# Optimization experiments

Measured on AMD Instinct MI355X. Metric: run time of the kernel, lower is better.

Reference implementation:

```python
"""Hybrid bidirectional encoder layer (Hymba-style parallel head groups), applied with shared weights to two request batches.

Per layer (sandwich RMSNorm around each sub-layer):
  h = RMSNorm(x)
  [p | q | k | v] = h @ w_in                      (one combined input projection)
  pool group : multi-scale centred mean pooling (windows 2,4,8,16 on 4 channel groups) minus token,
               per-group linear map, per-channel scale
  attn group : 12 heads, partial rotary (first quarter of head dims, theta 5e5), each head evaluates
               three centred dilated windows (128,1),(512,4),(2048,16) with stride-gathered keys;
               the three outputs are merged weighted by their softmax denominators (LongNet)
  x = x + RMSNorm(concat(RMSNorm(pool), RMSNorm(attn)) @ w_out)
  h = RMSNorm(x); u = DWConv3(h @ w_up); x = x + RMSNorm((gelu(u_gate) * u_val) @ w_down)

Inputs : x_prompt (BATCH, SEQ, D_MODEL), x_sample (DEC_BATCH, DEC_SEQ, D_MODEL), per-layer weights.
Outputs: (y_prompt (BATCH, SEQ, D_MODEL), y_sample (DEC_BATCH, DEC_SEQ, D_MODEL)).
"""
import jax, jax.numpy as jnp
from jax import lax

D_MODEL = 1024
BATCH = 8
SEQ = 2048
DEPTH = 1
DEC_BATCH = 2
DEC_SEQ = 16384

MIX_WIDTH = D_MODEL
POOL_WIDTH = MIX_WIDTH // 4
POOL_WINDOWS = (2, 4, 8, 16)
POOL_GROUPS = len(POOL_WINDOWS)
POOL_GROUP_DIM = POOL_WIDTH // POOL_GROUPS
ATTN_WIDTH = MIX_WIDTH - POOL_WIDTH
HEAD_DIM = 64
N_HEADS = ATTN_WIDTH // HEAD_DIM
DILATED_PATTERNS = ((128, 1), (512, 4), (2048, 16))
BAND_BLOCK = max(w // (2 * d) for w, d in DILATED_PATTERNS)
ROPE_THETA = 500000.0
ROPE_DIM = HEAD_DIM // 4
D_FF = 2816
CONV_WIDTH = 3
EPS = 1e-6
IN_WIDTH = POOL_WIDTH + 3 * ATTN_WIDTH


def rmsnorm(x, g):
    xf = x.astype(jnp.float32)
    y = xf * lax.rsqrt(jnp.mean(xf * xf, axis=-1, keepdims=True) + EPS)
    return (y * g.astype(jnp.float32)).astype(x.dtype)


def partial_rope(t, positions):
    inv_freq = ROPE_THETA ** (-jnp.arange(0, ROPE_DIM, 2, dtype=jnp.float32) / ROPE_DIM)
    ang = positions[:, None] * inv_freq[None, :]
    ang = jnp.concatenate([ang, ang], axis=-1)[None, :, None, :]
    cos, sin = jnp.cos(ang), jnp.sin(ang)
    tr, tp = t[..., :ROPE_DIM], t[..., ROPE_DIM:]
    half = ROPE_DIM // 2
    rot = jnp.concatenate([-tr[..., half:], tr[..., :half]], axis=-1)
    return jnp.concatenate([tr * cos + rot * sin, tp], axis=-1)


def pool_mixer(p, pool_w, pool_scale):
    B, S, _ = p.shape
    pg = p.astype(jnp.float32).reshape(B, S, POOL_GROUPS, POOL_GROUP_DIM)
    cs = jnp.concatenate([jnp.zeros_like(pg[:, :1]), jnp.cumsum(pg, axis=1)], axis=1)
    idx = jnp.arange(S)
    outs = []
    for g, w in enumerate(POOL_WINDOWS):
        lo = jnp.clip(idx - w // 2, 0, S)
        hi = jnp.clip(idx + w // 2, 0, S)
        total = cs[:, hi, g] - cs[:, lo, g]
        mean = total / (hi - lo).astype(jnp.float32)[None, :, None]
        outs.append(mean - pg[:, :, g])
    pooled = jnp.stack(outs, axis=2)
    mixed = jnp.einsum('bsgc,gce->bsge', pooled, pool_w.astype(jnp.float32))
    return mixed.reshape(B, S, POOL_WIDTH) * pool_scale.astype(jnp.float32)


def dilated_band_attention(q, k, v, dilation, radius):
    B, S, H, E = q.shape
    L = S // dilation

    def split(t):
        return t.reshape(B, L, dilation, H, E).transpose(0, 2, 3, 1, 4)

    qs, ks, vs = split(q), split(k), split(v)
    nb = -(-L // BAND_BLOCK)
    Lp = nb * BAND_BLOCK
    pad = Lp - L
    qs = jnp.pad(qs, ((0, 0), (0, 0), (0, 0), (0, pad), (0, 0)))
    kpad = ((0, 0), (0, 0), (0, 0), (BAND_BLOCK, pad + BAND_BLOCK), (0, 0))
    ks, vs = jnp.pad(ks, kpad), jnp.pad(vs, kpad)
    qb = qs.reshape(B, dilation, H, nb, BAND_BLOCK, E)

    def neighbours(t):
        tb = t.reshape(B, dilation, H, nb + 2, BAND_BLOCK, E)
        return jnp.concatenate([tb[:, :, :, :-2], tb[:, :, :, 1:-1], tb[:, :, :, 2:]], axis=-2)

    kb, vb = neighbours(ks), neighbours(vs)
    scores = jnp.einsum('bdhnqe,bdhnke->bdhnqk', qb, kb) * (E ** -0.5)
    blk = jnp.arange(nb)[:, None, None]
    qpos = blk * BAND_BLOCK + jnp.arange(BAND_BLOCK)[None, :, None]
    kpos = (blk - 1) * BAND_BLOCK + jnp.arange(3 * BAND_BLOCK)[None, None, :]
    valid = (jnp.abs(qpos - kpos) <= radius) & (kpos >= 0) & (kpos < L)
    scores = jnp.where(valid, scores, -jnp.inf)
    lse = jax.nn.logsumexp(scores, axis=-1)
    probs = jnp.exp(scores - lse[..., None])
    out = jnp.einsum('bdhnqk,bdhnke->bdhnqe', probs, vb)
    out = out.reshape(B, dilation, H, Lp, E)[:, :, :, :L].transpose(0, 3, 1, 2, 4).reshape(B, S, H, E)
    lse = lse.reshape(B, dilation, H, Lp)[..., :L].transpose(0, 3, 1, 2).reshape(B, S, H)
    return out, lse


def dilated_mixture_attention(q, k, v):
    outs, lses = [], []
    for window, dilation in DILATED_PATTERNS:
        o, l = dilated_band_attention(q, k, v, dilation, window // (2 * dilation))
        outs.append(o)
        lses.append(l)
    wts = jax.nn.softmax(jnp.stack(lses, axis=-1), axis=-1)
    return jnp.einsum('bshp,pbshe->bshe', wts, jnp.stack(outs, axis=0))


def encoder_layer(x, g_mix_pre, g_mix_post, w_in, pool_w, pool_scale, g_pool_out, g_attn_out,
                  w_out, g_ffn_pre, g_ffn_post, w_up, conv_w, conv_b, w_down):
    B, S, _ = x.shape
    h = rmsnorm(x, g_mix_pre)
    proj = h @ w_in
    p_in = proj[..., :POOL_WIDTH]
    q = proj[..., POOL_WIDTH:POOL_WIDTH + ATTN_WIDTH]
    k = proj[..., POOL_WIDTH + ATTN_WIDTH:POOL_WIDTH + 2 * ATTN_WIDTH]
    v = proj[..., POOL_WIDTH + 2 * ATTN_WIDTH:]
    pool_out = pool_mixer(p_in, pool_w, pool_scale)
    pos = jnp.arange(S, dtype=jnp.float32)
    q = partial_rope(q.astype(jnp.float32).reshape(B, S, N_HEADS, HEAD_DIM), pos)
    k = partial_rope(k.astype(jnp.float32).reshape(B, S, N_HEADS, HEAD_DIM), pos)
    v = v.astype(jnp.float32).reshape(B, S, N_HEADS, HEAD_DIM)
    attn_out = dilated_mixture_attention(q, k, v).reshape(B, S, ATTN_WIDTH)
    mixed = jnp.concatenate([rmsnorm(pool_out, g_pool_out), rmsnorm(attn_out, g_attn_out)],
                            axis=-1).astype(x.dtype)
    x = x + rmsnorm(mixed @ w_out, g_mix_post)
    h = rmsnorm(x, g_ffn_pre)
    u = h @ w_up
    half = CONV_WIDTH // 2
    up = jnp.pad(u, ((0, 0), (half, half), (0, 0)))
    uc = conv_b
    for j in range(CONV_WIDTH):
        uc = uc + up[:, j:j + S] * conv_w[j]
    gate, val = uc[..., :D_FF], uc[..., D_FF:]
    act = jax.nn.gelu(gate, approximate=False) * val
    x = x + rmsnorm(act @ w_down, g_ffn_post)
    return x


def setup_inputs(seed: int = 0) -> dict:
    key = jax.random.key(seed)
    ks = jax.random.split(key, 16)
    f32 = jnp.float32

    def nrm(k, shape, scale):
        return jax.random.normal(k, shape, f32) * scale

    def gain(k, shape):
        return 1.0 + 0.02 * jax.random.normal(k, shape, f32)

    return {
        "x_prompt": jax.random.normal(ks[0], (BATCH, SEQ, D_MODEL), f32),
        "x_sample": jax.random.normal(ks[1], (DEC_BATCH, DEC_SEQ, D_MODEL), f32),
        "g_mix_pre": gain(ks[2], (DEPTH, D_MODEL)),
        "g_mix_post": gain(ks[3], (DEPTH, D_MODEL)),
        "w_in": nrm(ks[4], (DEPTH, D_MODEL, IN_WIDTH), D_MODEL ** -0.5),
        "pool_w": nrm(ks[5], (DEPTH, POOL_GROUPS, POOL_GROUP_DIM, POOL_GROUP_DIM), POOL_GROUP_DIM ** -0.5),
        "pool_scale": gain(ks[6], (DEPTH, POOL_WIDTH)),
        "g_pool_out": gain(ks[7], (DEPTH, POOL_WIDTH)),
        "g_attn_out": gain(ks[8], (DEPTH, ATTN_WIDTH)),
        "w_out": nrm(ks[9], (DEPTH, MIX_WIDTH, D_MODEL), MIX_WIDTH ** -0.5),
        "g_ffn_pre": gain(ks[10], (DEPTH, D_MODEL)),
        "g_ffn_post": gain(ks[11], (DEPTH, D_MODEL)),
        "w_up": nrm(ks[12], (DEPTH, D_MODEL, 2 * D_FF), D_MODEL ** -0.5),
        "conv_w": nrm(ks[13], (DEPTH, CONV_WIDTH, 2 * D_FF), CONV_WIDTH ** -0.5),
        "conv_b": nrm(ks[14], (DEPTH, 2 * D_FF), 0.02),
        "w_down": nrm(ks[15], (DEPTH, D_FF, D_MODEL), D_FF ** -0.5),
    }


def reference(x_prompt, x_sample, g_mix_pre, g_mix_post, w_in, pool_w, pool_scale, g_pool_out,
              g_attn_out, w_out, g_ffn_pre, g_ffn_post, w_up, conv_w, conv_b, w_down):
    def run(x):
        for l in range(DEPTH):
            x = encoder_layer(x, g_mix_pre[l], g_mix_post[l], w_in[l], pool_w[l], pool_scale[l],
                              g_pool_out[l], g_attn_out[l], w_out[l], g_ffn_pre[l], g_ffn_post[l],
                              w_up[l], conv_w[l], conv_b[l], w_down[l])
        return x

    y_prompt = run(x_prompt)
    y_sample = run(x_sample)
    return (y_prompt, y_sample)
```

## Files before the change

### kernel.hip

```cpp
#include <hip/hip_runtime.h>
#include <hip/hip_cooperative_groups.h>
#include <cstdio>
#include <cstdint>
namespace cg = cooperative_groups;

#ifndef USE_CG_SYNC
#define USE_CG_SYNC 0
#endif

namespace pg8 {
#define PG8_LAS __attribute__((address_space(3)))
typedef unsigned short bf16_t;
typedef short bf16x8 __attribute__((ext_vector_type(8)));
typedef float f32x4 __attribute__((ext_vector_type(4)));
typedef unsigned u32x4 __attribute__((ext_vector_type(4)));
constexpr int BM = 256, BK = 64, HALF = 128, HTB = HALF * BK * 2, STAGE_BYTES = 8 * HTB, NXCD = 8, WGM = 8;

__host__ __device__ __forceinline__ int lds_byte(int r, int c) { const int st = (r >> 4) * 2 + (c >> 5), rr = r & 15, cc = c & 31, ob = rr * 64 + cc * 2; return st * 1024 + (ob ^ (((ob >> 9) & 1) << 5)); }
__host__ __device__ __forceinline__ void stage_rc(int b, int& R, int& C) { const int st = b / 1024, sb = b % 1024, swz = sb ^ (((sb >> 9) & 1) << 5); R = (st >> 1) * 16 + swz / 64; C = (st & 1) * 32 + (swz % 64) / 2; }
__host__ __device__ __forceinline__ int perm32(int rho) { const int n = rho >> 4, i = rho & 15; return 8 * (i >> 2) + 4 * n + (i & 3); }

constexpr int MTOK = 49152, NTOKP = 16384;
constexpr float C2 = 0.125f * 1.4426950408889634f;
struct Unit { int pm, pn; };
// ... 250 lines not shown
        const char* nA = has_next ? (const char*)g.A + (long)Epi::row0(nxt.pm) * rstep : cA; const char* nB = has_next ? (const char*)g.Bt + (size_t)nxt.pn * tstep : cB;
        for (int t = 0; t < nt; t += 2) {
            const bool last = (t == nt - 2);
            const char* a1 = cA + (size_t)(t + 1) * kstep;
            const char* a2 = last ? nA : cA + (size_t)(t + 2) * kstep; const char* b2 = last ? nB : cB + (size_t)(t + 2) * kstep;
            const char* a3 = a2 + kstep; const char* b3 = b2 + kstep;
            if (last && has_next) S.a_ready(nxt);
            if constexpr (Epi::MIDK_T > 0) { if (t == Epi::MIDK_T) E.midk(acc, cur, wr, fr); }
            if constexpr (SP2) {
            PG8_LDB(B0, 0, 0); PG8_LDB(B1, 0, 1); PG8_SCHED; PG8_LDA(At, 0, 0); PG8_STAGE(PG8_SA(1, 1), a1 + hstep, voffA);
            PG8_WAIT_V(8); PG8_WAIT_L(0); PG8_BAR; PG8_MMA(0, 0, At, B0); PG8_MMA(0, 1, At, B1); PG8_BAR; PG8_SCHED;
            PG8_LDA(At, 0, 1); PG8_STAGE(PG8_SB(0, 0), b2, voffB); PG8_STAGE(PG8_SB(0, 1), b2 + hstep, voffB); PG8_STAGE(PG8_SA(0, 0), a2, voffA);
            PG8_WAIT_V(8); PG8_WAIT_L(0); PG8_BAR; PG8_MMA(1, 0, At, B0); PG8_MMA(1, 1, At, B1); PG8_BAR; PG8_SCHED;
            PG8_LDB(B0, 1, 0); PG8_LDB(B1, 1, 1); PG8_SCHED; PG8_LDA(At, 1, 0); PG8_STAGE(PG8_SA(0, 1), a2 + hstep, voffA);
            PG8_WAIT_V(8); PG8_WAIT_L(0); PG8_BAR; PG8_MMA(0, 0, At, B0); PG8_MMA(0, 1, At, B1); PG8_BAR; PG8_SCHED;
            PG8_LDA(At, 1, 1); PG8_STAGE(PG8_SB(1, 0), b3, voffB); PG8_STAGE(PG8_SB(1, 1), b3 + hstep, voffB); PG8_STAGE(PG8_SA(1, 0), a3, voffA);
            PG8_WAIT_V(8); PG8_WAIT_L(0); PG8_BAR; PG8_MMA(1, 0, At, B0); PG8_MMA(1, 1, At, B1); PG8_BAR; PG8_SCHED;
            } else {
            PG8_LDB(B0, 0, 0); PG8_SCHED; PG8_LDA(At, 0, 0); PG8_STAGE(PG8_SA(1, 1), a1 + hstep, voffA);
            PG8_WAIT_L(8); PG8_BAR; PG8_WAIT_L(0); PG8_MMA(0, 0, At, B0); PG8_BAR; PG8_SCHED;
            PG8_LDB(B1, 0, 1); PG8_STAGE(PG8_SB(0, 0), b2, voffB);
            PG8_BAR; PG8_WAIT_L(0); PG8_MMA(0, 1, At, B1); PG8_BAR;
            PG8_LDA(At, 0, 1); PG8_STAGE(PG8_SA(0, 0), a2, voffA);
            PG8_BAR; PG8_WAIT_L(0); PG8_MMA(1, 0, At, B0); PG8_BAR; PG8_SCHED;
            PG8_STAGE(PG8_SB(0, 1), b2 + hstep, voffB);
            PG8_WAIT_V(6); PG8_BAR; PG8_MMA(1, 1, At, B1); PG8_BAR;
            PG8_LDB(B0, 1, 0); PG8_SCHED; PG8_LDA(At, 1, 0); PG8_STAGE(PG8_SA(0, 1), a2 + hstep, voffA);
            PG8_WAIT_L(8); PG8_BAR; PG8_WAIT_L(0); PG8_MMA(0, 0, At, B0); PG8_BAR; PG8_SCHED;
            PG8_LDB(B1, 1, 1); PG8_STAGE(PG8_SB(1, 0), b3, voffB);
            PG8_BAR; PG8_WAIT_L(0); PG8_MMA(0, 1, At, B1); PG8_BAR;
            PG8_LDA(At, 1, 1); PG8_STAGE(PG8_SA(1, 0), a3, voffA);
            PG8_BAR; PG8_WAIT_L(0); PG8_MMA(1, 0, At, B0); PG8_BAR; PG8_SCHED;
            PG8_STAGE(PG8_SB(1, 1), b3 + hstep, voffB);
            PG8_WAIT_V(6); PG8_BAR; PG8_MMA(1, 1, At, B1); PG8_BAR;
            }
        }
        if constexpr (ALIGN_EPI) { if (wr == 0) PG8_BAR; }
        if constexpr (!Epi::AFTER_DRAIN) { if constexpr (Epi::NEEDS_LDS) E.run(acc, cur, wr, wc, lds + 132096); else E(acc, cur, wr, wc, fr, fq); S.done(cur); }
        if (!has_next) break;
#pragma unroll
        for (int a = 0; a < 2; ++a)
#pragma unroll
            for (int b = 0; b < 2; ++b)
#pragma unroll
                for (int m = 0; m < 4; ++m)
#pragma unroll
                    for (int n = 0; n < 2; ++n) acc[a][b][m][n] = (f32x4){0.f, 0.f, 0.f, 0.f};
        cur = nxt; cA = nA; cB = nB; ++ui;
        if constexpr (ALIGN_EPI) { if (wr == 1) PG8_BAR; }
    }
    PG8_WAIT_V(0);
    if constexpr (!ALIGN_EPI) { if (wr == 0) PG8_BAR; }
    PG8_BAR;
#undef PG8_SA
#undef PG8_SB
#undef PG8_STAGE
#undef PG8_LDA
#undef PG8_LDB
#undef PG8_MMA
#undef PG8_WAIT_V
#undef PG8_WAIT_L
#undef PG8_BAR
#undef PG8_SCHED
}
}

constexpr int NWAVES = 8, NTHR = 512;
constexpr int DM = 1024, M = 49152, NTP = 16384, SP = 2048, SS = 16384;
constexpr int NIN = 2560, DFF = 2816, NUP = 5632, NH = 12, HD = 64, PW = 256;
constexpr float EPS = 1e-6f;

constexpr size_t MiB = 1u << 20;
constexpr size_t WS_CTL = 0, CTL_ZERO_BYTES = 65536;
constexpr size_t WS_ROPE = 1 * MiB;
constexpr size_t WS_WIN = 2 * MiB, WS_WOUT = 8 * MiB, WS_WUP = 10 * MiB, WS_WDN = 21 * MiB;
constexpr size_t WS_SSQ = 27 * MiB;
constexpr size_t WS_RS1 = 30 * MiB, WS_RS2 = 31 * MiB;
constexpr size_t WS_H = 32 * MiB;
constexpr size_t WS_P = 128 * MiB, WS_Q = 152 * MiB, WS_K = 224 * MiB, WS_V = 296 * MiB, WS_Y = 128 * MiB;
constexpr size_t WS_X1 = 392 * MiB;
constexpr size_t WS_ACT = 128 * MiB, WS_Z = 32 * MiB, WS_END = 489 * MiB;
constexpr int CW_BAR = 4096;

constexpr int RING_BYTES = 131072, LDSCTL_OFF = RING_BYTES, MISC_OFF = LDSCTL_OFF + 320, LDS_BYTES = 147456;

#define GAS __attribute__((address_space(1)))
#define LAS __attribute__((address_space(3)))
typedef unsigned short bf16;
typedef unsigned v4u __attribute__((ext_vector_type(4)));
typedef unsigned v2u __attribute__((ext_vector_type(2)));
typedef float f32x4 __attribute__((ext_vector_type(4)));
#define LDS_WAIT() asm volatile("s_waitcnt lgkmcnt(0)" ::: "memory")

__device__ __forceinline__ unsigned f2bf(float f) { unsigned u = __builtin_bit_cast(unsigned, f); return (u + 0x7fffu + ((u >> 16) & 1u)) >> 16; }
__device__ __forceinline__ unsigned pk2(float lo, float hi) { return f2bf(lo) | (f2bf(hi) << 16); }
__device__ __forceinline__ float bflo(unsigned w) { return __builtin_bit_cast(float, w << 16); }
__device__ __forceinline__ float bfhi(unsigned w) { return __builtin_bit_cast(float, w & 0xffff0000u); }

#define XB_TMO      128
#define XB_XCNT(j)  (256  + 64 * (j))
#define XB_XSUB(j)  (1280 + 64 * (j))
#define XB_XGEN(j)  (2304 + 64 * (j))
#define XB_TOP      3328
#define XB_TOPGEN   3392
#define XCD_BAR_WORDS 3456
#define XB_SPIN_CAP (1u << 18)
__device__ __forceinline__ unsigned xb_ld(unsigned* p)              { return __hip_atomic_load(p, __ATOMIC_RELAXED, __HIP_MEMORY_SCOPE_AGENT); }
__device__ __forceinline__ unsigned xb_add(unsigned* p, unsigned v) { return __hip_atomic_fetch_add(p, v, __ATOMIC_RELAXED, __HIP_MEMORY_SCOPE_AGENT); }
__device__ __forceinline__ unsigned xb_xcc_id() { return (unsigned)__builtin_amdgcn_s_getreg((3 << 11) | 20) & 0xFu; }
#define XB_SPIN(cond, bar) do { unsigned _sp = 0; while (cond) { __builtin_amdgcn_s_sleep(1); \
    if ((++_sp & 255u) == 0u) { if (xb_ld(&(bar)[XB_TMO])) break; if (_sp > XB_SPIN_CAP) { atomicAdd(&(bar)[XB_TMO], 1u); break; } } } } while (0)
struct XcdBarrier { unsigned* bar; unsigned x; volatile LAS unsigned* st; };
__device__ __forceinline__ XcdBarrier xcd_barrier_post(unsigned* bar, volatile LAS unsigned* st) {
    XcdBarrier b; b.bar = bar; b.x = xb_xcc_id(); b.st = st;
    if (threadIdx.x == 0) (void)xb_add(&bar[XB_XCNT(b.x)], 1u);
    return b;
}
__device__ __forceinline__ void xcd_barrier_complete(unsigned* bar, unsigned x, unsigned& nloc, unsigned& nx) {
    const unsigned G = gridDim.x * gridDim.y * gridDim.z;
    unsigned sum, cnt, mine, sp = 0u;
    for (;;) {
        sum = 0u; cnt = 0u; mine = 0u;
#pragma unroll
        for (unsigned j = 0; j < 16; ++j) { const unsigned c = xb_ld(&bar[XB_XCNT(j)]); sum += c; cnt += (c > 0u) ? 1u : 0u; mine = (j == x) ? c : mine; }
        if (sum == G) break;
        __builtin_amdgcn_s_sleep(1);
        if ((++sp & 255u) == 0u) { if (xb_ld(&bar[XB_TMO])) break; if (sp > XB_SPIN_CAP) { atomicAdd(&bar[XB_TMO], 1u); break; } }
    }
    nloc = mine > 0u ? mine : 1u; nx = cnt > 0u ? cnt : 1u;
}
__device__ __forceinline__ void xcd_barrier(const XcdBarrier& b) {
    asm volatile("s_waitcnt vmcnt(0)" ::: "memory");
    __syncthreads();
    if (threadIdx.x == 0) {
        unsigned* bar = b.bar;
        __builtin_amdgcn_s_waitcnt(0);
        unsigned nloc = b.st[0], nx = b.st[1];
        if (nloc == 0u) { xcd_barrier_complete(bar, b.x, nloc, nx); b.st[0] = nloc; b.st[1] = nx; }
        const unsigned old = xb_add(&bar[XB_XSUB(b.x)], 1u);
        const unsigned gen = old / nloc;
        if (old + 1u == (gen + 1u) * nloc) {
            __builtin_amdgcn_fence(__ATOMIC_RELEASE, "agent");
            asm volatile("s_waitcnt vmcnt(0)" ::: "memory");
            const unsigned og = xb_add(&bar[XB_TOP], 1u);
            const unsigned tg = og / nx;
            if (og + 1u == (tg + 1u) * nx) xb_add(&bar[XB_TOPGEN], 1u);
            else XB_SPIN(xb_ld(&bar[XB_TOPGEN]) == tg, bar);
            __builtin_amdgcn_fence(__ATOMIC_ACQUIRE, "agent");
            xb_add(&bar[XB_XGEN(b.x)], 1u);
            asm volatile("s_waitcnt vmcnt(0)" ::: "memory");
        } else {
            XB_SPIN(xb_ld(&bar[XB_XGEN(b.x)]) == gen, bar);
            __builtin_amdgcn_fence(__ATOMIC_ACQUIRE, "agent");
            asm volatile("s_waitcnt vmcnt(0)" ::: "memory");
        }
    }
    __syncthreads();
}

__device__ __forceinline__ float wave_sum(float v) {
#pragma unroll
    for (int o = 1; o < 64; o <<= 1) v += __shfl_xor(v, o);
    return v;
}
__device__ __forceinline__ const float* xrow_ptr(const float* xp, const float* xs, int m) { return m < NTP ? xp + (size_t)m * DM : xs + (size_t)(m - NTP) * DM; }
__device__ __forceinline__ void seq_of(int m, int& s0, int& S) { if (m < NTP) { s0 = m & ~(SP - 1); S = SP; } else { s0 = NTP + ((m - NTP) & ~(SS - 1)); S = SS; } }

// ... 56 lines not shown
#define Wt_out ((bf16*)(ws + WS_WOUT))
#define Wt_up ((bf16*)(ws + WS_WUP))
#define Wt_dn ((bf16*)(ws + WS_WDN))
#define rope ((float*)(ws + WS_ROPE))
#define Hb ((bf16*)(ws + WS_H))
#define Pb ((bf16*)(ws + WS_P))
#define Qb ((bf16*)(ws + WS_Q))
#define Kb ((bf16*)(ws + WS_K))
#define Vb ((bf16*)(ws + WS_V))
#define Yb ((bf16*)(ws + WS_Y))
#define ACTb ((bf16*)(ws + WS_ACT))
#define Zb ((bf16*)(ws + WS_Z))
#define SSQ ((float*)(ws + WS_SSQ))
#define RS1 ((float*)(ws + WS_RS1))
#define RS2 ((float*)(ws + WS_RS2))
#define MIXb ((bf16*)(ws + WS_X1))
#define X1b ((bf16*)(ws + WS_X1))

    for (int u = tid; u < (LDS_BYTES - LDSCTL_OFF) / 4; u += NTHR) ((LAS unsigned*)(L + LDSCTL_OFF))[u] = 0u;
    __syncthreads();
#if !USE_CG_SYNC
    XcdBarrier bar = xcd_barrier_post((unsigned*)(ws + WS_CTL) + CW_BAR, (volatile LAS unsigned*)(L + MISC_OFF) + 8);
#define GRID_BAR() xcd_barrier(bar)
#else
#define GRID_BAR() grid.sync()
#endif
#define GRID_BAR_CG() grid.sync()

#ifndef SKIP_P0
    {
        int tid0 = threadIdx.x; asm volatile("" : "+v"(tid0)); const int tid = tid0, lane = tid0 & 63;
        LAS float* scr = (LAS float*)(L + wave * 16384);
        constexpr int I_IN = (DM / 64) * (NIN / 32), I_OUT = (DM / 64) * (DM / 32), I_UP = (DM / 64) * (NUP / 32), I_DN = (DFF / 64) * (DM / 32);
        constexpr int NITEMS = I_IN + I_OUT + I_UP + I_DN;
        for (int it = gw; it < NITEMS; it += NGW) {
            int r = it;
            if (r < I_IN) { p0_transpose_item(w_in, DM, NIN, Wt_in, scr, r, lane, g_mix_pre, g_mix_pre, DM); continue; } r -= I_IN;
            if (r < I_OUT) { p0_transpose_item(w_out, DM, DM, Wt_out, scr, r, lane, g_pool_out, g_attn_out, PW); continue; } r -= I_OUT;
            if (r < I_UP) { p0_transpose_item(w_up, DM, NUP, Wt_up, scr, r, lane, g_ffn_pre, g_ffn_pre, DM, true); continue; } r -= I_UP;
            p0_transpose_item(w_down, DFF, DM, Wt_dn, scr, r, lane);
        }
        for (int idx = bx * NTHR + tid; idx < SS * 8; idx += G * NTHR) {
            const int t = idx >> 3, i = idx & 7;
            double x = (double)t * ROPE_REV[i]; x -= __builtin_rint(x);
            const float xf = (float)x;
            rope[t * 16 + i] = __builtin_amdgcn_cosf(xf); rope[t * 16 + 8 + i] = __builtin_amdgcn_sinf(xf);
        }
        for (int mb = gw; mb < M; mb += 4 * NGW) {
            f32x4 v[4][4];
#pragma unroll
            for (int k = 0; k < 4; ++k) { const f32x4* xr = (const f32x4*)xrow_ptr(xp, xs, mb + k * NGW) + lane;
#pragma unroll
                for (int j = 0; j < 4; ++j) v[k][j] = __builtin_nontemporal_load(xr + 64 * j); }
#pragma unroll
            for (int k = 0; k < 4; ++k) { const int m = mb + k * NGW; float sq = 0.f;
#pragma unroll
                for (int j = 0; j < 4; ++j) sq += (v[k][j].x * v[k][j].x + v[k][j].y * v[k][j].y) + (v[k][j].z * v[k][j].z + v[k][j].w * v[k][j].w);
                const float r = 1.f / sqrtf(wave_sum(sq) * (1.f / DM) + EPS);
                if (lane == 0) RS1[m] = r;
                unsigned long long* o8 = (unsigned long long*)(Hb + (size_t)m * DM) + lane;
#pragma unroll
                for (int j = 0; j < 4; ++j) o8[64 * j] = (unsigned long long)pk2(v[k][j].x, v[k][j].y) | ((unsigned long long)pk2(v[k][j].z, v[k][j].w) << 32); }
        }
    }
#endif
    GRID_BAR();
    if (gridDim.x > 65535u) GRID_BAR_CG();

#ifndef SKIP_P1
    {
        pg8::Gemm g{Hb, Wt_in, M, NIN, DM}; pg8::StaticOrder S; S.init(M, NIN, G, bx);
        pg8::EpiProj E{Pb, Qb, rope, RS1};
        pg8::gemm_phase<pg8::EpiProj, pg8::StaticOrder, true, true>(L, g, S, E);
    }
#endif
    GRID_BAR();

#ifndef SKIP_P2A
    {
        int tida = threadIdx.x; asm volatile("" : "+v"(tida));
        const int lane_a = tida & 63, fr = lane_a & 15, fq = lane_a >> 4, vrow = lane_a >> 3, vch = lane_a & 7;
        LAS unsigned char* OACC = L;
        LAS float* MLA = (LAS float*)(L + 65536);
        LAS unsigned char* VST = L + 67584 + wave * 6144;
        constexpr int NUNIT = NH * (M / 256);
        const int nu = vcu < NUNIT ? (NUNIT - vcu + G - 1) / G : 0, nj = nu * 6;
        typedef short s16x4 __attribute__((ext_vector_type(4)));
        typedef short v4i16_t __attribute__((ext_vector_type(4)));
#define ATT_PARAMS(J, h_, m0_, S_, B_, Bo_, d_, p_, off_) do { const int ui_ = (J) / 6, jb_ = (J) - 6 * ui_; const int unit_ = ui_ * G + vcu; h_ = unit_ / (M / 256); m0_ = (unit_ % (M / 256)) * 256; \
            int s0_; seq_of(m0_, s0_, S_); p_ = jb_ >> 1; const int tau_ = wave + 8 * (jb_ & 1); d_ = p_ == 0 ? 1 : (p_ == 1 ? 4 : 16); \
            Bo_ = p_ == 0 ? 16 * tau_ : (p_ == 1 ? 64 * (tau_ >> 2) + (tau_ & 3) : tau_); B_ = (m0_ - s0_) + Bo_; off_ = ((size_t)h_ * M + s0_) * 64; } while (0)
#define ATT_QLOAD(B_, d_, S_, off_) do { const char* Qh_ = (const char*)(Qb + (off_)); const unsigned tq_ = (unsigned)((B_) + (d_) * fr); \
            qf[0] = *(const pg8::bf16x8*)(Qh_ + (tq_ * 128u + 16u * fq)); qf[1] = *(const pg8::bf16x8*)(Qh_ + (tq_ * 128u + 16u * fq) + 64); } while (0)
  \
#define ATT_KLOAD(third, B_, d_, S_, off_) do { const char* Kh_ = (const char*)(Kb + (off_)); const int tv0_ = (B_) + (d_) * (48 * (third) + vrow - 64), sv_ = 8 * (d_); \
            _Pragma("unroll") for (int j = 0; j < 6; ++j) { const unsigned tk = (unsigned)min(max(tv0_ + j * sv_, 0), (S_) - 1); \
            kreg[6 * (third) + j] = *(const v4u*)(Kh_ + (tk * 128u + 16u * (unsigned)(vch ^ ((4 * j + (vrow >> 1)) & 7)))); } } while (0)
#define ATT_VLOAD(third, B_, d_, S_, off_) do { const char* Vh_ = (const char*)(Vb + (off_)); const int tv0_ = (B_) + (d_) * (48 * (third) + vrow - 64), sv_ = 8 * (d_); \
            _Pragma("unroll") for (int j = 0; j < 6; ++j) { const unsigned tk = (unsigned)min(max(tv0_ + j * sv_, 0), (S_) - 1); \
            vreg[6 * (third) + j] = *(const v4u*)(Vh_ + (tk * 128u + vsw)); } } while (0)
        const unsigned vsw = 16u * (unsigned)(vch ^ (((vrow >> 1) & 3) << 1));
        pg8::bf16x8 qf[2]; v4u kreg[18], vreg[18];
        int h = 0, m0 = 0, S = 1, B = 0, Bo = 0, d = 1, p = 0; size_t off = 0;
        if (nj > 0) { ATT_PARAMS(0, h, m0, S, B, Bo, d, p, off); ATT_QLOAD(B, d, S, off); ATT_KLOAD(0, B, d, S, off); ATT_KLOAD(1, B, d, S, off); ATT_KLOAD(2, B, d, S, off); ATT_VLOAD(0, B, d, S, off); ATT_VLOAD(1, B, d, S, off); ATT_VLOAD(2, B, d, S, off); }
#pragma unroll 1
        for (int J = 0; J < nj; ++J) {
            int hn, m0n, Sn, Bn, Bon, dn, pn; size_t offn; { const int Jn = J + 1 < nj ? J + 1 : J; ATT_PARAMS(Jn, hn, m0n, Sn, Bn, Bon, dn, pn, offn); }
            f32x4 sc[9];
#pragma unroll
            for (int third = 0; third < 3; ++third) {
                { const char* Kh_ = (const char*)(Kb + offn); const int tv0_ = Bn + dn * (48 * third + vrow - 64), sv_ = 8 * dn;
#pragma unroll
                  for (int j = 0; j < 6; ++j) { *(LAS v4u*)(VST + (8 * j + vrow) * 128 + 16 * vch) = kreg[6 * third + j];
                      const unsigned tk = (unsigned)min(max(tv0_ + j * sv_, 0), Sn - 1);
                      kreg[6 * third + j] = *(const v4u*)(Kh_ + (tk * 128u + 16u * (unsigned)(vch ^ ((4 * j + (vrow >> 1)) & 7)))); } }
#pragma unroll
                for (int pc = 0; pc < 3; ++pc) { const int R = 16 * pc + fr, ks_ = (R >> 1) & 7;
                    const pg8::bf16x8 k0 = *(const LAS pg8::bf16x8*)(VST + R * 128 + 16 * (fq ^ ks_)), k1 = *(const LAS pg8::bf16x8*)(VST + R * 128 + 16 * ((fq + 4) ^ ks_));
                    f32x4 c = (f32x4){0.f, 0.f, 0.f, 0.f};
                    c = __builtin_amdgcn_mfma_f32_16x16x32_bf16(k0, qf[0], c, 0, 0, 0);
                    c = __builtin_amdgcn_mfma_f32_16x16x32_bf16(k1, qf[1], c, 0, 0, 0); sc[3 * third + pc] = c; }
            }
            ATT_QLOAD(Bn, dn, Sn, offn);
#define ATT_VIMAGE(third) do { const char* Vh_ = (const char*)(Vb + offn); const int tv0_ = Bn + dn * (48 * (third) + vrow - 64), sv_ = 8 * dn; \
                  _Pragma("unroll") for (int j = 0; j < 6; ++j) { *(LAS v4u*)(VST + (8 * j + vrow) * 128 + 16 * vch) = vreg[6 * (third) + j]; \
                      const unsigned tk = (unsigned)min(max(tv0_ + j * sv_, 0), Sn - 1); \
                      vreg[6 * (third) + j] = *(const v4u*)(Vh_ + (tk * 128u + vsw)); } } while (0)
            ATT_VIMAGE(0);
#pragma unroll
            for (int r = 0; r < 4; ++r) { if (4 * fq + r < fr) sc[0][r] = -INFINITY; if (4 * fq + r > fr) sc[8][r] = -INFINITY; }
            if (B - 64 * d < 0 || B + 79 * d >= S) {
                const int klo = 64 - (B >> (2 * p)), khi = 64 + ((S - 1 - B) >> (2 * p));
                const int lo_l = klo - 4 * fq, hi_l = khi - 4 * fq;
#pragma unroll
                for (int kb = 0; kb < 9; ++kb)
#pragma unroll
                    for (int r = 0; r < 4; ++r) { if (16 * kb + r < lo_l || 16 * kb + r > hi_l) sc[kb][r] = -INFINITY; }
            }
            float mx = __builtin_fmaxf(__builtin_fmaxf(sc[0][0], sc[0][1]), __builtin_fmaxf(sc[0][2], sc[0][3]));
#pragma unroll
            for (int kb = 1; kb < 9; ++kb) { mx = __builtin_fmaxf(__builtin_fmaxf(mx, sc[kb][0]), sc[kb][1]); mx = __builtin_fmaxf(__builtin_fmaxf(mx, sc[kb][2]), sc[kb][3]); }
            mx = rows_max(mx);
            float ls = 0.f;
            s16x4 pf[9];
#pragma unroll
            for (int kb = 0; kb < 9; ++kb) { f32x4 e;
#pragma unroll
                for (int r = 0; r < 4; ++r) { e[r] = __builtin_amdgcn_exp2f(sc[kb][r] - mx); ls += e[r]; }
                v2u w; w.x = pg8::cvt_pk_bf16(e[0], e[1]); w.y = pg8::cvt_pk_bf16(e[2], e[3]); pf[kb] = __builtin_bit_cast(s16x4, w); }
            ls = rows_sum(ls);
            f32x4 o[4];
#pragma unroll
            for (int nb = 0; nb < 4; ++nb) o[nb] = (f32x4){0.f, 0.f, 0.f, 0.f};
#pragma unroll
            for (int third = 0; third < 3; ++third) {
                if (third > 0) ATT_VIMAGE(third);
#pragma unroll
                for (int pc = 0; pc < 3; ++pc) {
                    const int R = 16 * pc + 4 * fq + (fr >> 2), pp = fr & 3;
#pragma unroll
                    for (int nb = 0; nb < 4; ++nb) {
                        const s16x4 vt = __builtin_bit_cast(s16x4, __builtin_amdgcn_ds_read_tr16_b64_v4i16((LAS v4i16_t*)(VST + R * 128 + 16 * ((2 * nb + (pp >> 1)) ^ (((R >> 1) & 3) << 1)) + 8 * (pp & 1))));
                        o[nb] = __builtin_amdgcn_mfma_f32_16x16x16bf16_1k(vt, pf[3 * third + pc], o[nb], 0, 0, 0);
                    }
                }
            }
            const int u = Bo + d * fr, sw = (u ^ (u >> 4)) & 15;
            if (p > 0) {
                const float ma = MLA[2 * u], la = MLA[2 * u + 1];
                const float mn = fmaxf(ma, mx), fa = __builtin_amdgcn_exp2f(ma - mn), fb = __builtin_amdgcn_exp2f(mx - mn);
                ls = la * fa + ls * fb; mx = mn;
#pragma unroll
                for (int nb = 0; nb < 4; ++nb) { const f32x4 oa = *(LAS f32x4*)(OACC + u * 256 + 16 * ((4 * nb + fq) ^ sw)); o[nb] = oa * fa + o[nb] * fb; }
            }
            if (p < 2) {
                if (fq == 0) { MLA[2 * u] = mx; MLA[2 * u + 1] = ls; }
#pragma unroll
                for (int nb = 0; nb < 4; ++nb) *(LAS f32x4*)(OACC + u * 256 + 16 * ((4 * nb + fq) ^ sw)) = o[nb];
            } else {
                const float inv = 1.f / ls;
                bf16* op = MIXb + (size_t)(m0 + u) * DM + PW + h * 64 + 4 * fq;
                float sq = 0.f;
#pragma unroll
                for (int nb = 0; nb < 4; ++nb) { const f32x4 ov = o[nb] * inv; sq += (ov[0] * ov[0] + ov[1] * ov[1]) + (ov[2] * ov[2] + ov[3] * ov[3]);
                    v2u w; w.x = pg8::cvt_pk_bf16(ov[0], ov[1]); w.y = pg8::cvt_pk_bf16(ov[2], ov[3]); *(v2u*)(op + 16 * nb) = w; }
                sq = rows_sum(sq);
                if (fq == 0) SSQ[(size_t)(m0 + u) * NH + h] = sq;
            }
            if ((J & 1) == 1) __syncthreads();
            h = hn; m0 = m0n; S = Sn; B = Bn; Bo = Bon; d = dn; p = pn; off = offn;
        }
#undef ATT_PARAMS
#undef ATT_VIMAGE
#undef ATT_QLOAD
#undef ATT_KLOAD
#undef ATT_VLOAD
    }
#endif
#ifndef SKIP_P2B
    {
        int tidp = threadIdx.x; asm volatile("" : "+v"(tidp));
        const int lp = tidp & 63, fr = lp & 15, fq = lp >> 4;
        constexpr int PPITCH = 528;
        LAS unsigned char* PST = L;
        LAS unsigned char* POOL = L + 80 * PPITCH;
        LAS float* SSP = (LAS float*)(L + 144 * PPITCH);
        const int g = wave & 3, th = wave >> 2;
        pg8::bf16x8 wf[4][2];
#pragma unroll
        for (int eb = 0; eb < 4; ++eb)
#pragma unroll
            for (int ks = 0; ks < 2; ++ks) { const float* wp = pool_w + ((size_t)(g * 64 + 32 * ks + 8 * fq) * 64 + 16 * eb + fr);
                v4u w; w.x = pk2(wp[0], wp[64]); w.y = pk2(wp[128], wp[192]); w.z = pk2(wp[256], wp[320]); w.w = pk2(wp[384], wp[448]); wf[eb][ks] = __builtin_bit_cast(pg8::bf16x8, w); }
        for (int item = bx; item < M / 64; item += G) {
            const int m0 = item * 64;
            int s0, S; seq_of(m0, s0, S);
            const int t0 = m0 - s0;
            for (int q = tidp; q < 80 * 32; q += NTHR) { const int row = q >> 5, ch = q & 31; const int t = t0 - 8 + row;
                if (t >= 0 && t < S) *(LAS v4u*)(PST + row * PPITCH + 16 * ch) = *(const v4u*)(Pb + (size_t)(s0 + t) * PW + 8 * ch); }
            __syncthreads();
            { const int tok = tidp >> 3, part = tidp & 7, gg = part >> 1, hw = 1 << gg; const int t = t0 + tok;
              const int lo = (t - hw) > 0 ? (t - hw) : 0, hi = (t + hw) < S ? (t + hw) : S;
              float sum[32];
#pragma unroll
              for (int i = 0; i < 32; ++i) sum[i] = 0.f;
              for (int tr = lo; tr < hi; ++tr) { const LAS v4u* rp = (const LAS v4u*)(PST + (tr - t0 + 8) * PPITCH + 64 * part);
#pragma unroll
                  for (int c = 0; c < 4; ++c) { const v4u w = rp[c]; sum[8 * c + 0] += bflo(w.x); sum[8 * c + 1] += bfhi(w.x); sum[8 * c + 2] += bflo(w.y); sum[8 * c + 3] += bfhi(w.y);
                      sum[8 * c + 4] += bflo(w.z); sum[8 * c + 5] += bfhi(w.z); sum[8 * c + 6] += bflo(w.w); sum[8 * c + 7] += bfhi(w.w); } }
              const float rc = 1.f / (float)(hi - lo);
              const LAS v4u* cp = (const LAS v4u*)(PST + (tok + 8) * PPITCH + 64 * part);
#pragma unroll
              for (int c = 0; c < 4; ++c) { const v4u w = cp[c]; v4u o;
                  o.x = pk2(sum[8 * c + 0] * rc - bflo(w.x), sum[8 * c + 1] * rc - bfhi(w.x)); o.y = pk2(sum[8 * c + 2] * rc - bflo(w.y), sum[8 * c + 3] * rc - bfhi(w.y));
                  o.z = pk2(sum[8 * c + 4] * rc - bflo(w.z), sum[8 * c + 5] * rc - bfhi(w.z)); o.w = pk2(sum[8 * c + 6] * rc - bflo(w.w), sum[8 * c + 7] * rc - bfhi(w.w));
                  *(LAS v4u*)(POOL + tok * PPITCH + 64 * part + 16 * c) = o; } }
            __syncthreads();
            f32x4 acc[2][4];
#pragma unroll
            for (int tb = 0; tb < 2; ++tb) {
                const LAS unsigned char* prow = POOL + (32 * th + 16 * tb + fr) * PPITCH + 128 * g + 16 * fq;
                const pg8::bf16x8 b0 = *(const LAS pg8::bf16x8*)(prow), b1 = *(const LAS pg8::bf16x8*)(prow + 64);
#pragma unroll
                for (int eb = 0; eb < 4; ++eb) { f32x4 c = (f32x4){0.f, 0.f, 0.f, 0.f};
                    c = __builtin_amdgcn_mfma_f32_16x16x32_bf16(wf[eb][0], b0, c, 0, 0, 0); c = __builtin_amdgcn_mfma_f32_16x16x32_bf16(wf[eb][1], b1, c, 0, 0, 0);
                    const f32x4 sv = *(const f32x4*)(pool_scale + g * 64 + 16 * eb + 4 * fq); acc[tb][eb] = c * sv; }
                float sq = 0.f;
#pragma unroll
                for (int eb = 0; eb < 4; ++eb) sq += (acc[tb][eb][0] * acc[tb][eb][0] + acc[tb][eb][1] * acc[tb][eb][1]) + (acc[tb][eb][2] * acc[tb][eb][2] + acc[tb][eb][3] * acc[tb][eb][3]);
                sq += __shfl_xor(sq, 16); sq += __shfl_xor(sq, 32);
                if (fq == 0) SSP[(32 * th + 16 * tb + fr) * 4 + g] = sq;
            }
            __syncthreads();
#pragma unroll
            for (int tb = 0; tb < 2; ++tb) { const int tok = 32 * th + 16 * tb + fr; const f32x4 pp = *(const LAS f32x4*)(SSP + tok * 4);
                const float r = 1.f / sqrtf(((pp[0] + pp[1]) + (pp[2] + pp[3])) * (1.f / PW) + EPS);
                bf16* op = MIXb + (size_t)(m0 + tok) * DM + g * 64 + 4 * fq;
#pragma unroll
                for (int eb = 0; eb < 4; ++eb) { const f32x4 v = acc[tb][eb] * r; v2u w; w.x = pg8::cvt_pk_bf16(v[0], v[1]); w.y = pg8::cvt_pk_bf16(v[2], v[3]); *(v2u*)(op + 16 * eb) = w; } }
        }
        __syncthreads();
    }
#endif
    GRID_BAR();

#ifndef SKIP_P3
    {
        pg8::Gemm g{MIXb, Wt_out, M, DM, DM}; pg8::StaticOrder S; S.init(M, DM, G, bx);
        pg8::EpiOutProj E{Yb, DM, SSQ};
        pg8::gemm_phase<pg8::EpiOutProj, pg8::StaticOrder, true, true>(L, g, S, E);
    }
#endif
    GRID_BAR();

#ifndef SKIP_P4
    { int tid4 = threadIdx.x; asm volatile("" : "+v"(tid4)); const int lane = tid4 & 63;
    for (int mb = gw; mb < M; mb += 4 * NGW) {
        f32x4 y[4][4], x[4][4];
#pragma unroll
// ... 79 lines not shown
```

Before: 1.701 ms.

## Stream attention Q/K/V tiles via async global_load_lds into a 4-slot per-wave ring

Replaces the register-staged K/V prefetch (36 v4u registers copied into LDS) with direct global-to-LDS loads (global_load_lds) into a 4-slot, 2KB-per-slot ring per wave, issued three tiles ahead of use across work-item boundaries. The goal is lower VGPR pressure and no register-to-LDS copies, while keeping memory latency hidden. The per-wave LDS region grows from 6 KB to 8 KB and the LDS control block is moved to the end of LDS to make room. The scheme depends on exact vmcnt/lgkmcnt accounting, which is fragile, and the V reads now wait on lgkmcnt before each group of MFMAs.

```diff
diff --git a/kernel.hip b/kernel.hip
--- a/kernel.hip
+++ b/kernel.hip
@@ -356,7 +356,7 @@
 constexpr size_t WS_ACT = 128 * MiB, WS_Z = 32 * MiB, WS_END = 489 * MiB;
 constexpr int CW_BAR = 4096;
 
-constexpr int RING_BYTES = 131072, LDSCTL_OFF = RING_BYTES, MISC_OFF = LDSCTL_OFF + 320, LDS_BYTES = 147456;
+constexpr int RING_BYTES = 131072, LDS_BYTES = 147456, LDSCTL_OFF = LDS_BYTES - 1024, MISC_OFF = LDSCTL_OFF + 320;
 
 #define GAS __attribute__((address_space(1)))
 #define LAS __attribute__((address_space(3)))
@@ -579,7 +579,7 @@
         const int lane_a = tida & 63, fr = lane_a & 15, fq = lane_a >> 4, vrow = lane_a >> 3, vch = lane_a & 7;
         LAS unsigned char* OACC = L;
         LAS float* MLA = (LAS float*)(L + 65536);
-        LAS unsigned char* VST = L + 67584 + wave * 6144;
+        LAS unsigned char* VST = L + 67584 + wave * 8192;
         constexpr int NUNIT = NH * (M / 256);
         const int nu = vcu < NUNIT ? (NUNIT - vcu + G - 1) / G : 0, nj = nu * 6;
         typedef short s16x4 __attribute__((ext_vector_type(4)));
@@ -587,43 +587,32 @@
 #define ATT_PARAMS(J, h_, m0_, S_, B_, Bo_, d_, p_, off_) do { const int ui_ = (J) / 6, jb_ = (J) - 6 * ui_; const int unit_ = ui_ * G + vcu; h_ = unit_ / (M / 256); m0_ = (unit_ % (M / 256)) * 256; \
             int s0_; seq_of(m0_, s0_, S_); p_ = jb_ >> 1; const int tau_ = wave + 8 * (jb_ & 1); d_ = p_ == 0 ? 1 : (p_ == 1 ? 4 : 16); \
             Bo_ = p_ == 0 ? 16 * tau_ : (p_ == 1 ? 64 * (tau_ >> 2) + (tau_ & 3) : tau_); B_ = (m0_ - s0_) + Bo_; off_ = ((size_t)h_ * M + s0_) * 64; } while (0)
-#define ATT_QLOAD(B_, d_, S_, off_) do { const char* Qh_ = (const char*)(Qb + (off_)); const unsigned tq_ = (unsigned)((B_) + (d_) * fr); \
-            qf[0] = *(const pg8::bf16x8*)(Qh_ + (tq_ * 128u + 16u * fq)); qf[1] = *(const pg8::bf16x8*)(Qh_ + (tq_ * 128u + 16u * fq) + 64); } while (0)
-  \
-#define ATT_KLOAD(third, B_, d_, S_, off_) do { const char* Kh_ = (const char*)(Kb + (off_)); const int tv0_ = (B_) + (d_) * (48 * (third) + vrow - 64), sv_ = 8 * (d_); \
-            _Pragma("unroll") for (int j = 0; j < 6; ++j) { const unsigned tk = (unsigned)min(max(tv0_ + j * sv_, 0), (S_) - 1); \
-            kreg[6 * (third) + j] = *(const v4u*)(Kh_ + (tk * 128u + 16u * (unsigned)(vch ^ ((4 * j + (vrow >> 1)) & 7)))); } } while (0)
-#define ATT_VLOAD(third, B_, d_, S_, off_) do { const char* Vh_ = (const char*)(Vb + (off_)); const int tv0_ = (B_) + (d_) * (48 * (third) + vrow - 64), sv_ = 8 * (d_); \
-            _Pragma("unroll") for (int j = 0; j < 6; ++j) { const unsigned tk = (unsigned)min(max(tv0_ + j * sv_, 0), (S_) - 1); \
-            vreg[6 * (third) + j] = *(const v4u*)(Vh_ + (tk * 128u + vsw)); } } while (0)
         const unsigned vsw = 16u * (unsigned)(vch ^ (((vrow >> 1) & 3) << 1));
-        pg8::bf16x8 qf[2]; v4u kreg[18], vreg[18];
+#define ATT_ISSUE(g_, i_, B_, d_, S_, off_) do { \
+            _Pragma("unroll") for (int j = 0; j < 2; ++j) { const int r_ = 8 * j + vrow; const char* src_; \
+                if ((i_) == 0) { src_ = (const char*)(Qb + (off_)) + ((unsigned)((B_) + (d_) * r_) * 128u + 16u * (unsigned)(vch ^ ((4 * j + (vrow >> 1)) & 7))); } \
+                else if ((i_) < 10) { const unsigned tk = (unsigned)min(max((B_) + (d_) * (16 * ((i_) - 1) + r_ - 64), 0), (S_) - 1); src_ = (const char*)(Kb + (off_)) + (tk * 128u + 16u * (unsigned)(vch ^ ((4 * j + (vrow >> 1)) & 7))); } \
+                else { const unsigned tk = (unsigned)min(max((B_) + (d_) * (16 * ((i_) - 10) + r_ - 64), 0), (S_) - 1); src_ = (const char*)(Vb + (off_)) + (tk * 128u + vsw); } \
+                __builtin_amdgcn_global_load_lds((const unsigned*)src_, (LAS unsigned*)(VST + ((((g_)) & 3) << 11) + j * 1024), 16, 0, 0); } } while (0)
+#define ATT_AHEAD(i_) do { asm volatile("s_waitcnt lgkmcnt(0)" ::: "memory"); if ((i_) < 19) ATT_ISSUE(gb + (i_), (i_), B, d, S, off); else ATT_ISSUE(gb + (i_), (i_) - 19, Bn, dn, Sn, offn); } while (0)
+#define ATT_READY() asm volatile("s_waitcnt vmcnt(6)" ::: "memory")
+        pg8::bf16x8 qf[2];
         int h = 0, m0 = 0, S = 1, B = 0, Bo = 0, d = 1, p = 0; size_t off = 0;
-        if (nj > 0) { ATT_PARAMS(0, h, m0, S, B, Bo, d, p, off); ATT_QLOAD(B, d, S, off); ATT_KLOAD(0, B, d, S, off); ATT_KLOAD(1, B, d, S, off); ATT_KLOAD(2, B, d, S, off); ATT_VLOAD(0, B, d, S, off); ATT_VLOAD(1, B, d, S, off); ATT_VLOAD(2, B, d, S, off); }
+        if (nj > 0) { ATT_PARAMS(0, h, m0, S, B, Bo, d, p, off); ATT_ISSUE(0, 0, B, d, S, off); ATT_ISSUE(1, 1, B, d, S, off); ATT_ISSUE(2, 2, B, d, S, off); }
 #pragma unroll 1
         for (int J = 0; J < nj; ++J) {
             int hn, m0n, Sn, Bn, Bon, dn, pn; size_t offn; { const int Jn = J + 1 < nj ? J + 1 : J; ATT_PARAMS(Jn, hn, m0n, Sn, Bn, Bon, dn, pn, offn); }
+            const int gb = 19 * J;
             f32x4 sc[9];
-#pragma unroll
-            for (int third = 0; third < 3; ++third) {
-                { const char* Kh_ = (const char*)(Kb + offn); const int tv0_ = Bn + dn * (48 * third + vrow - 64), sv_ = 8 * dn;
-#pragma unroll
-                  for (int j = 0; j < 6; ++j) { *(LAS v4u*)(VST + (8 * j + vrow) * 128 + 16 * vch) = kreg[6 * third + j];
-                      const unsigned tk = (unsigned)min(max(tv0_ + j * sv_, 0), Sn - 1);
-                      kreg[6 * third + j] = *(const v4u*)(Kh_ + (tk * 128u + 16u * (unsigned)(vch ^ ((4 * j + (vrow >> 1)) & 7)))); } }
-#pragma unroll
-                for (int pc = 0; pc < 3; ++pc) { const int R = 16 * pc + fr, ks_ = (R >> 1) & 7;
-                    const pg8::bf16x8 k0 = *(const LAS pg8::bf16x8*)(VST + R * 128 + 16 * (fq ^ ks_)), k1 = *(const LAS pg8::bf16x8*)(VST + R * 128 + 16 * ((fq + 4) ^ ks_));
-                    f32x4 c = (f32x4){0.f, 0.f, 0.f, 0.f};
-                    c = __builtin_amdgcn_mfma_f32_16x16x32_bf16(k0, qf[0], c, 0, 0, 0);
-                    c = __builtin_amdgcn_mfma_f32_16x16x32_bf16(k1, qf[1], c, 0, 0, 0); sc[3 * third + pc] = c; }
-            }
-            ATT_QLOAD(Bn, dn, Sn, offn);
-#define ATT_VIMAGE(third) do { const char* Vh_ = (const char*)(Vb + offn); const int tv0_ = Bn + dn * (48 * (third) + vrow - 64), sv_ = 8 * dn; \
-                  _Pragma("unroll") for (int j = 0; j < 6; ++j) { *(LAS v4u*)(VST + (8 * j + vrow) * 128 + 16 * vch) = vreg[6 * (third) + j]; \
-                      const unsigned tk = (unsigned)min(max(tv0_ + j * sv_, 0), Sn - 1); \
-                      vreg[6 * (third) + j] = *(const v4u*)(Vh_ + (tk * 128u + vsw)); } } while (0)
-            ATT_VIMAGE(0);
+            { ATT_AHEAD(3); ATT_READY(); const LAS unsigned char* sl = VST + ((gb & 3) << 11); const int ks_ = (fr >> 1) & 7;
+              qf[0] = *(const LAS pg8::bf16x8*)(sl + fr * 128 + 16 * (fq ^ ks_)); qf[1] = *(const LAS pg8::bf16x8*)(sl + fr * 128 + 16 * ((fq + 4) ^ ks_)); }
+#pragma unroll
+            for (int kb = 0; kb < 9; ++kb) { ATT_AHEAD(kb + 4); ATT_READY();
+                const LAS unsigned char* sl = VST + (((gb + 1 + kb) & 3) << 11); const int ks_ = (fr >> 1) & 7;
+                const pg8::bf16x8 k0 = *(const LAS pg8::bf16x8*)(sl + fr * 128 + 16 * (fq ^ ks_)), k1 = *(const LAS pg8::bf16x8*)(sl + fr * 128 + 16 * ((fq + 4) ^ ks_));
+                f32x4 c = (f32x4){0.f, 0.f, 0.f, 0.f};
+                c = __builtin_amdgcn_mfma_f32_16x16x32_bf16(k0, qf[0], c, 0, 0, 0);
+                c = __builtin_amdgcn_mfma_f32_16x16x32_bf16(k1, qf[1], c, 0, 0, 0); sc[kb] = c; }
 #pragma unroll
             for (int r = 0; r < 4; ++r) { if (4 * fq + r < fr) sc[0][r] = -INFINITY; if (4 * fq + r > fr) sc[8][r] = -INFINITY; }
             if (B - 64 * d < 0 || B + 79 * d >= S) {
@@ -650,17 +639,16 @@
 #pragma unroll
             for (int nb = 0; nb < 4; ++nb) o[nb] = (f32x4){0.f, 0.f, 0.f, 0.f};
 #pragma unroll
-            for (int third = 0; third < 3; ++third) {
-                if (third > 0) ATT_VIMAGE(third);
-#pragma unroll
-                for (int pc = 0; pc < 3; ++pc) {
-                    const int R = 16 * pc + 4 * fq + (fr >> 2), pp = fr & 3;
-#pragma unroll
-                    for (int nb = 0; nb < 4; ++nb) {
-                        const s16x4 vt = __builtin_bit_cast(s16x4, __builtin_amdgcn_ds_read_tr16_b64_v4i16((LAS v4i16_t*)(VST + R * 128 + 16 * ((2 * nb + (pp >> 1)) ^ (((R >> 1) & 3) << 1)) + 8 * (pp & 1))));
-                        o[nb] = __builtin_amdgcn_mfma_f32_16x16x16bf16_1k(vt, pf[3 * third + pc], o[nb], 0, 0, 0);
-                    }
-                }
+            for (int kb = 0; kb < 9; ++kb) { ATT_AHEAD(kb + 13); ATT_READY();
+                const LAS unsigned char* sl = VST + (((gb + 10 + kb) & 3) << 11);
+                const int R = 4 * fq + (fr >> 2), pp = fr & 3;
+                s16x4 vt[4];
+#pragma unroll
+                for (int nb = 0; nb < 4; ++nb) { const unsigned a_ = (unsigned)(size_t)(sl + R * 128 + 16 * ((2 * nb + (pp >> 1)) ^ (((R >> 1) & 3) << 1)) + 8 * (pp & 1));
+                    asm volatile("ds_read_b64_tr_b16 %0, %1" : "=v"(vt[nb]) : "v"(a_) : "memory"); }
+                asm volatile("s_waitcnt lgkmcnt(0)" ::: "memory"); __builtin_amdgcn_sched_barrier(0);
+#pragma unroll
+                for (int nb = 0; nb < 4; ++nb) o[nb] = __builtin_amdgcn_mfma_f32_16x16x16bf16_1k(vt[nb], pf[kb], o[nb], 0, 0, 0);
             }
             const int u = Bo + d * fr, sw = (u ^ (u >> 4)) & 15;
             if (p > 0) {
@@ -684,14 +672,14 @@
                 sq = rows_sum(sq);
                 if (fq == 0) SSQ[(size_t)(m0 + u) * NH + h] = sq;
             }
-            if ((J & 1) == 1) __syncthreads();
+            if ((J & 1) == 1) { asm volatile("s_waitcnt lgkmcnt(0)" ::: "memory"); __builtin_amdgcn_s_barrier(); asm volatile("" ::: "memory"); }
             h = hn; m0 = m0n; S = Sn; B = Bn; Bo = Bon; d = dn; p = pn; off = offn;
         }
+        asm volatile("s_waitcnt vmcnt(0)" ::: "memory"); __syncthreads();
 #undef ATT_PARAMS
-#undef ATT_VIMAGE
-#undef ATT_QLOAD
-#undef ATT_KLOAD
-#undef ATT_VLOAD
+#undef ATT_ISSUE
+#undef ATT_AHEAD
+#undef ATT_READY
     }
 #endif
 #ifndef SKIP_P2B
```

New measurement: 1.669 ms. No clear change (-1.9%).
